# Optimization experiments

Measured on AMD Instinct MI355X. Metric: run time of the kernel, lower is better.

Reference implementation:

```python
import math
import jax, jax.numpy as jnp
from jax import lax

D_MODEL = 4096
BATCH = 4
SEQ = 2048
DEPTH = 1
DEC_BATCH = 128
DEC_SEQ = 1

MIX_WIDTH = 2 * D_MODEL
SSD_WIDTH = MIX_WIDTH // 2
GDN_WIDTH = MIX_WIDTH - SSD_WIDTH
SSD_HEAD_DIM = 64
SSD_HEADS = SSD_WIDTH // SSD_HEAD_DIM
SSD_GROUPS = 8
SSD_HPG = SSD_HEADS // SSD_GROUPS
SSD_STATE = 128
SSD_CONV_DIM = SSD_WIDTH + 2 * SSD_GROUPS * SSD_STATE
GDN_HEAD_DIM = 128
GDN_HEADS = GDN_WIDTH // GDN_HEAD_DIM
GDN_QK_WIDTH = GDN_HEADS * GDN_HEAD_DIM
GDN_CONV_DIM = 2 * GDN_QK_WIDTH + GDN_WIDTH
CONV_K = 4
CHUNK = 64
D_IN_PROJ = SSD_WIDTH + SSD_CONV_DIM + SSD_HEADS + GDN_CONV_DIM + GDN_WIDTH + 2 * GDN_HEADS
ALPHA = (2 * DEPTH) ** 0.25
DEEPNORM_BETA = (8 * DEPTH) ** -0.25
NORM_EPS = 1e-6


def _split_points():
    sizes = [SSD_WIDTH, SSD_CONV_DIM, SSD_HEADS, GDN_CONV_DIM, GDN_WIDTH, GDN_HEADS, GDN_HEADS]
    pts, acc = [], 0
    for s in sizes[:-1]:
        acc += s
        pts.append(acc)
    return pts


def _causal_conv_silu(u, prev, w, b):
    L = u.shape[1]
    full = jnp.concatenate([prev.astype(u.dtype), u], axis=1)
    acc = full[:, 0:L] * w[0]
    for j in range(1, CONV_K):
        acc = acc + full[:, j:j + L] * w[j]
    if b is not None:
        acc = acc + b
    return jax.nn.silu(acc), full[:, L:]


def _to_chunks(a, q, nc):
    pad = nc * q - a.shape[1]
    a = jnp.pad(a, [(0, 0), (0, pad)] + [(0, 0)] * (a.ndim - 2))
    a = a.reshape((a.shape[0], nc, q) + a.shape[2:])
    return jnp.moveaxis(a, 1, 0)


def _from_chunks(ys, L):
    ys = jnp.moveaxis(ys, 0, 1)
    return ys.reshape((ys.shape[0], -1) + ys.shape[3:])[:, :L]


def _ssd_scan(xdt, dA, Bm, Cm, h0):
    L = xdt.shape[1]
    q = min(CHUNK, L)
    nc = -(-L // q)
    tri = jnp.tril(jnp.ones((q, q), bool))[None, :, :, None, None]

    def step(h, inp):
        xdt_c, dA_c, B_c, C_c = inp
        cum = jnp.cumsum(dA_c, axis=1)
        decay = jnp.exp(jnp.where(tri, cum[:, :, None] - cum[:, None, :], -jnp.inf))
        cb = jnp.einsum('btgn,bsgn->btsg', C_c, B_c)
        y = jnp.einsum('btsg,btsgh,bsghp->btghp', cb, decay, xdt_c)
        y = y + jnp.einsum('btgn,bghpn->btghp', C_c, h) * jnp.exp(cum)[..., None]
        last = cum[:, -1]
        w_s = jnp.exp(last[:, None] - cum)
        h = h * jnp.exp(last)[..., None, None] + jnp.einsum('bsgn,bsgh,bsghp->bghpn', B_c, w_s, xdt_c)
        return h, y

    hT, ys = lax.scan(step, h0, (_to_chunks(xdt, q, nc), _to_chunks(dA, q, nc),
                                 _to_chunks(Bm, q, nc), _to_chunks(Cm, q, nc)))
    return _from_chunks(ys, L), hT


def _gdn_scan(qh, kh, vh, g, beta, S0):
    L = qh.shape[1]
    q = min(CHUNK, L)
    nc = -(-L // q)
    tri = jnp.tril(jnp.ones((q, q), bool))
    tri_strict = jnp.tril(jnp.ones((q, q), bool), -1)
    eye = jnp.eye(q, dtype=jnp.float32)

    def step(S, inp):
        q_c, k_c, v_c, g_c, b_c = inp
        cum = jnp.cumsum(g_c, axis=1)
        cum_h = jnp.moveaxis(cum, 1, 2)
        b_h = jnp.moveaxis(b_c, 1, 2)
        decay = jnp.exp(jnp.where(tri, cum_h[..., :, None] - cum_h[..., None, :], -jnp.inf))
        kk = jnp.einsum('bthd,bshd->bhts', k_c, k_c)
        M = jnp.where(tri_strict, kk * decay * b_h[..., :, None], 0.0) + eye
        v_beta = jnp.einsum('bthd,bth->bhtd', v_c, b_c)
        k_beta = jnp.einsum('bthd,bth->bhtd', k_c, b_c * jnp.exp(cum))
        U = lax.linalg.triangular_solve(M, v_beta, left_side=True, lower=True)
        W = lax.linalg.triangular_solve(M, k_beta, left_side=True, lower=True)
        v_new = U - jnp.einsum('bhtk,bhkv->bhtv', W, S)
        qk = jnp.einsum('bthd,bshd->bhts', q_c, k_c) * decay
        o = (jnp.einsum('bthk,bhkv->bthv', q_c * jnp.exp(cum)[..., None], S)
             + jnp.einsum('bhts,bhsv->bthv', qk, v_new))
        last = cum_h[..., -1]
        S = (S * jnp.exp(last)[..., None, None]
             + jnp.einsum('bshk,bhs,bhsv->bhkv', k_c, jnp.exp(last[..., None] - cum_h), v_new))
        return S, o

    ST, os_ = lax.scan(step, S0, (_to_chunks(qh, q, nc), _to_chunks(kh, q, nc), _to_chunks(vh, q, nc),
                                  _to_chunks(g, q, nc), _to_chunks(beta, q, nc)))
    return _from_chunks(os_, L), ST


def _rms(x):
    return x * lax.rsqrt(jnp.mean(x * x, axis=-1, keepdims=True) + NORM_EPS)


def _l2norm(x):
    return x * lax.rsqrt(jnp.sum(x * x, axis=-1, keepdims=True) + NORM_EPS)


def _layernorm(x, g, b):
    xf = x.astype(jnp.float32)
    mu = jnp.mean(xf, axis=-1, keepdims=True)
    xc = xf - mu
    var = jnp.mean(xc * xc, axis=-1, keepdims=True)
    return (xc * lax.rsqrt(var + 1e-5) * g + b).astype(x.dtype)


def _layer(x, h_ssd, conv_ssd, s_gdn, conv_gdn, w_in, ssd_conv_w, ssd_conv_b, ssd_dt_bias, ssd_a_log,
           ssd_d, ssd_norm_w, gdn_conv_w, gdn_dt_bias, gdn_a_log, gdn_norm_w, w_out, ln_g, ln_b):
    f32 = jnp.float32
    Bsz, L, _ = x.shape
    proj = x @ w_in
    z_s, xbc, dt_raw, qkv, z_g, b_raw, a_raw = jnp.split(proj, _split_points(), axis=-1)

    xbc, conv_ssd_new = _causal_conv_silu(xbc, conv_ssd, ssd_conv_w, ssd_conv_b)
    xs, Bm, Cm = jnp.split(xbc.astype(f32), [SSD_WIDTH, SSD_WIDTH + SSD_GROUPS * SSD_STATE], axis=-1)
    xs = xs.reshape(Bsz, L, SSD_GROUPS, SSD_HPG, SSD_HEAD_DIM)
    Bm = Bm.reshape(Bsz, L, SSD_GROUPS, SSD_STATE)
    Cm = Cm.reshape(Bsz, L, SSD_GROUPS, SSD_STATE)
    dt = jax.nn.softplus(dt_raw.astype(f32) + ssd_dt_bias).reshape(Bsz, L, SSD_GROUPS, SSD_HPG)
    A = -jnp.exp(ssd_a_log.astype(f32)).reshape(SSD_GROUPS, SSD_HPG)
    h0 = h_ssd.astype(f32).reshape(Bsz, SSD_GROUPS, SSD_HPG, SSD_HEAD_DIM, SSD_STATE)
    y, h_new = _ssd_scan(xs * dt[..., None], dt * A, Bm, Cm, h0)
    y = y + xs * ssd_d.astype(f32).reshape(SSD_GROUPS, SSD_HPG)[..., None]
    u = y.reshape(Bsz, L, SSD_WIDTH) * jax.nn.silu(z_s.astype(f32))
    y_ssd = _rms(u.reshape(Bsz, L, SSD_GROUPS, -1)).reshape(Bsz, L, SSD_WIDTH) * ssd_norm_w

    qkv, conv_gdn_new = _causal_conv_silu(qkv, conv_gdn, gdn_conv_w, None)
    qg, kg, vg = jnp.split(qkv.astype(f32), [GDN_QK_WIDTH, 2 * GDN_QK_WIDTH], axis=-1)
    qg = _l2norm(qg.reshape(Bsz, L, GDN_HEADS, GDN_HEAD_DIM)) * (GDN_HEAD_DIM ** -0.5)
    kg = _l2norm(kg.reshape(Bsz, L, GDN_HEADS, GDN_HEAD_DIM))
    vg = vg.reshape(Bsz, L, GDN_HEADS, GDN_HEAD_DIM)
    beta = jax.nn.sigmoid(b_raw.astype(f32))
    g = -jnp.exp(gdn_a_log.astype(f32)) * jax.nn.softplus(a_raw.astype(f32) + gdn_dt_bias)
    o, s_new = _gdn_scan(qg, kg, vg, g, beta, s_gdn.astype(f32))
    zg = jax.nn.silu(z_g.astype(f32)).reshape(Bsz, L, GDN_HEADS, GDN_HEAD_DIM)
    y_gdn = (_rms(o) * gdn_norm_w * zg).reshape(Bsz, L, GDN_WIDTH)

    mix = jnp.concatenate([y_ssd, y_gdn], axis=-1).astype(x.dtype)
    out = mix @ w_out
    x_new = _layernorm(ALPHA * x + out, ln_g, ln_b)
    h_new = h_new.reshape(Bsz, SSD_HEADS, SSD_HEAD_DIM, SSD_STATE)
    return x_new, h_new, conv_ssd_new, s_new, conv_gdn_new


def setup_inputs(seed: int = 0) -> dict:
    key = jax.random.key(seed)
    ks = jax.random.split(key, 24)
    f32 = jnp.float32

    def nrm(k, shape, s):
        return s * jax.random.normal(k, shape, f32)

    def dt_bias(k, n):
        dt = jnp.exp(jax.random.uniform(k, (DEPTH, n), f32, math.log(1e-3), math.log(1e-1)))
        return dt + jnp.log(-jnp.expm1(-dt))

    def a_log(k, n):
        return jnp.log(jax.random.uniform(k, (DEPTH, n), f32, 1.0, 16.0))

    return {
        'x_prompt': nrm(ks[0], (BATCH, SEQ, D_MODEL), 1.0),
        'x_sample': nrm(ks[1], (DEC_BATCH, DEC_SEQ, D_MODEL), 1.0),
        'state_ssd': nrm(ks[2], (DEPTH, DEC_BATCH, SSD_HEADS, SSD_HEAD_DIM, SSD_STATE), 0.5),
        'state_ssd_conv': nrm(ks[3], (DEPTH, DEC_BATCH, CONV_K - 1, SSD_CONV_DIM), 1.0),
        'state_gdn': nrm(ks[4], (DEPTH, DEC_BATCH, GDN_HEADS, GDN_HEAD_DIM, GDN_HEAD_DIM), GDN_HEAD_DIM ** -0.5),
        'state_gdn_conv': nrm(ks[5], (DEPTH, DEC_BATCH, CONV_K - 1, GDN_CONV_DIM), 1.0),
        'w_in': nrm(ks[6], (DEPTH, D_MODEL, D_IN_PROJ), D_MODEL ** -0.5),
        'ssd_conv_w': nrm(ks[7], (DEPTH, CONV_K, SSD_CONV_DIM), CONV_K ** -0.5),
        'ssd_conv_b': nrm(ks[8], (DEPTH, SSD_CONV_DIM), 0.02),
        'ssd_dt_bias': dt_bias(ks[9], SSD_HEADS),
        'ssd_a_log': a_log(ks[10], SSD_HEADS),
        'ssd_d': 1.0 + nrm(ks[11], (DEPTH, SSD_HEADS), 0.1),
        'ssd_norm_w': 1.0 + nrm(ks[12], (DEPTH, SSD_WIDTH), 0.1),
        'gdn_conv_w': nrm(ks[13], (DEPTH, CONV_K, GDN_CONV_DIM), CONV_K ** -0.5),
        'gdn_dt_bias': dt_bias(ks[14], GDN_HEADS),
        'gdn_a_log': a_log(ks[15], GDN_HEADS),
        'gdn_norm_w': 1.0 + nrm(ks[16], (DEPTH, GDN_HEAD_DIM), 0.1),
        'w_out': nrm(ks[17], (DEPTH, MIX_WIDTH, D_MODEL), DEEPNORM_BETA * MIX_WIDTH ** -0.5),
        'ln_g': 1.0 + nrm(ks[18], (DEPTH, D_MODEL), 0.1),
        'ln_b': nrm(ks[19], (DEPTH, D_MODEL), 0.02),
    }


def reference(x_prompt, x_sample, state_ssd, state_ssd_conv, state_gdn, state_gdn_conv, w_in, ssd_conv_w,
              ssd_conv_b, ssd_dt_bias, ssd_a_log, ssd_d, ssd_norm_w, gdn_conv_w, gdn_dt_bias, gdn_a_log,
              gdn_norm_w, w_out, ln_g, ln_b):
    bp = x_prompt.shape[0]
    hp, hs = x_prompt, x_sample
    p_ssd, p_ssd_conv, p_gdn, p_gdn_conv = [], [], [], []
    s_ssd, s_ssd_conv, s_gdn, s_gdn_conv = [], [], [], []
    for l in range(DEPTH):
        wl = (w_in[l], ssd_conv_w[l], ssd_conv_b[l], ssd_dt_bias[l], ssd_a_log[l], ssd_d[l], ssd_norm_w[l],
              gdn_conv_w[l], gdn_dt_bias[l], gdn_a_log[l], gdn_norm_w[l], w_out[l], ln_g[l], ln_b[l])
        hp, a1, a2, a3, a4 = _layer(
            hp,
            jnp.zeros((bp, SSD_HEADS, SSD_HEAD_DIM, SSD_STATE), jnp.float32),
            jnp.zeros((bp, CONV_K - 1, SSD_CONV_DIM), x_prompt.dtype),
            jnp.zeros((bp, GDN_HEADS, GDN_HEAD_DIM, GDN_HEAD_DIM), jnp.float32),
            jnp.zeros((bp, CONV_K - 1, GDN_CONV_DIM), x_prompt.dtype),
            *wl)
        p_ssd.append(a1); p_ssd_conv.append(a2); p_gdn.append(a3); p_gdn_conv.append(a4)
        hs, b1, b2, b3, b4 = _layer(hs, state_ssd[l], state_ssd_conv[l], state_gdn[l], state_gdn_conv[l], *wl)
# ... rest of the reference not shown
```

## Files before the change

kernel.hip:

```cpp
#include <hip/hip_runtime.h>
#include <cstdio>
#include <cstdint>

#ifndef PROBE_REP
#define PROBE_REP 0
#endif
#ifndef MK_FUSED
#define MK_FUSED 1
#endif

#define LAS __attribute__((address_space(3)))
typedef unsigned short bf16_t;
typedef short bf16x8 __attribute__((ext_vector_type(8)));
typedef float f32x4 __attribute__((ext_vector_type(4)));
typedef float f32x2v __attribute__((ext_vector_type(2)));
typedef unsigned u32x4 __attribute__((ext_vector_type(4)));
typedef unsigned u32x2 __attribute__((ext_vector_type(2)));

constexpr int DM = 4096, NTP = 8192, NTS = 128, NTOK = 8320, MPAD = 8448;
constexpr int NPROJ = 26752, P_LD = 26624, NPAD = 26880, MIXW = 8192, G_LD = 256;
constexpr int C_ZS = 0, C_XBC = 4096, C_QKV = 10240, C_ZG = 22528;
constexpr float ALPHA = 1.189207115002721f;
constexpr int LDS_BYTES = 163840;
constexpr int LDS_MISC = LDS_BYTES - 64;

constexpr size_t OFF_BAR = 0;
constexpr size_t OFF_XB  = 16384;
constexpr size_t OFF_WB  = OFF_XB  + (size_t)MPAD * DM * 2;
constexpr size_t OFF_WOB = OFF_WB  + (size_t)NPAD * DM * 2;
constexpr size_t OFF_P   = OFF_WOB + (size_t)DM * MIXW * 2;
constexpr size_t OFF_G32 = OFF_P   + (size_t)MPAD * P_LD * 2;
constexpr size_t OFF_MIX = OFF_G32 + (size_t)MPAD * G_LD * 4;
constexpr size_t OFF_U32 = OFF_MIX + (size_t)MPAD * MIXW * 2;
constexpr size_t OFF_R   = OFF_U32 + (size_t)MPAD * DM * 4;
constexpr size_t WS_END  = OFF_R   + (size_t)MPAD * DM * 4;
constexpr int QCTR_WORD = 3584;

constexpr size_t O_YP = 0;
constexpr size_t O_YS = O_YP + (size_t)NTP * DM;
constexpr size_t O_SSD_P = O_YS + (size_t)NTS * DM;
constexpr size_t O_SSDC_P = O_SSD_P + (size_t)4 * 64 * 64 * 128;
constexpr size_t O_GDN_P = O_SSDC_P + (size_t)4 * 3 * 6144;
constexpr size_t O_GDNC_P = O_GDN_P + (size_t)4 * 32 * 128 * 128;
constexpr size_t O_SSD_S = O_GDNC_P + (size_t)4 * 3 * 12288;
constexpr size_t O_SSDC_S = O_SSD_S + (size_t)128 * 64 * 64 * 128;
constexpr size_t O_GDN_S = O_SSDC_S + (size_t)128 * 3 * 6144;
constexpr size_t O_GDNC_S = O_GDN_S + (size_t)128 * 32 * 128 * 128;

struct Params {
    const float* x_prompt; const float* x_sample; const float* state_ssd; const float* state_ssd_conv; const float* state_gdn; const float* state_gdn_conv;
    const float* w_in; const float* ssd_conv_w; const float* ssd_conv_b; const float* ssd_dt_bias; const float* ssd_a_log; const float* ssd_d; const float* ssd_norm_w;
    const float* gdn_conv_w; const float* gdn_dt_bias; const float* gdn_a_log; const float* gdn_norm_w; const float* w_out; const float* ln_g; const float* ln_b;
    float* out; unsigned char* ws;
};

__device__ __forceinline__ unsigned cvt_pk_bf16(float lo, float hi) { unsigned r; asm volatile("v_cvt_pk_bf16_f32 %0, %1, %2" : "=v"(r) : "v"(lo), "v"(hi)); return r; }
__device__ __forceinline__ float bf2f(bf16_t v) { return __uint_as_float(((unsigned)v) << 16); }
__device__ __forceinline__ bf16_t f2bf(float f) { unsigned u = __float_as_uint(f); u += 0x7FFFu + ((u >> 16) & 1u); return (bf16_t)(u >> 16); }
__device__ __forceinline__ float silu_f(float x) { return x / (1.f + __expf(-x)); }
__device__ __forceinline__ float sigmoid_f(float x) { return 1.f / (1.f + __expf(-x)); }
__device__ __forceinline__ float softplus_f(float x) { return x > 20.f ? x : log1pf(expf(x)); }
__device__ __forceinline__ f32x4 ldbf4(const bf16_t* p) { const u32x2 v = *(const u32x2*)p; f32x4 r; r[0] = __uint_as_float(v[0] << 16); r[1] = __uint_as_float(v[0] & 0xffff0000u); r[2] = __uint_as_float(v[1] << 16); r[3] = __uint_as_float(v[1] & 0xffff0000u); return r; }
__device__ __forceinline__ int opaque_tid() { int t = threadIdx.x; asm volatile("" : "+v"(t)); return t; }
__device__ __forceinline__ float wave_sum(float v) {
#pragma unroll
    for (int m = 32; m >= 1; m >>= 1) v += __shfl_xor(v, m);
    return v;
}

#define XB_TMO      128
#define XB_XCNT(j)  (256  + 64 * (j))
#define XB_XSUB(j)  (1280 + 64 * (j))
#define XB_XGEN(j)  (2304 + 64 * (j))
#define XB_TOP      3328
#define XB_TOPGEN   3392
#define XCD_BAR_WORDS 3456
#define XB_SPIN_CAP (1u << 18)
__device__ __forceinline__ unsigned xb_ld(unsigned* p)              { return __hip_atomic_load(p, __ATOMIC_RELAXED, __HIP_MEMORY_SCOPE_AGENT); }
// ... 45 lines not shown
            __builtin_amdgcn_fence(__ATOMIC_ACQUIRE, "agent");
            asm volatile("s_waitcnt vmcnt(0)" ::: "memory");
        }
    }
    __syncthreads();
}

namespace pg8 {
constexpr int BM = 256, BK = 64, HALF = 128, HTB = HALF * BK * 2, STAGE_BYTES = 8 * HTB, NXCD = 8, WGM = 8;
__host__ __device__ __forceinline__ int lds_byte(int r, int c) { const int st = (r >> 4) * 2 + (c >> 5), rr = r & 15, cc = c & 31, ob = rr * 64 + cc * 2; return st * 1024 + (ob ^ (((ob >> 9) & 1) << 5)); }
__host__ __device__ __forceinline__ void stage_rc(int b, int& R, int& C) { const int st = b / 1024, sb = b % 1024, swz = sb ^ (((sb >> 9) & 1) << 5); R = (st >> 1) * 16 + swz / 64; C = (st & 1) * 32 + (swz % 64) / 2; }
__host__ __device__ __forceinline__ int perm32(int rho) { const int n = rho >> 4, i = rho & 15; return 8 * (i >> 2) + 4 * n + (i & 3); }
struct Unit { int pm, pn; };
struct Gemm { const bf16_t* A; const bf16_t* Bt; int M, N, K; };
struct StaticOrder {
    int nM, nN, nwg, G, c;
    __host__ __device__ void init(int M, int N, int G_, int c_) { nM = M / BM; nN = N / BM; nwg = nM * nN; G = G_; c = c_; }
    __host__ __device__ bool next(int i, Unit& u) const {
        const long L = (long)i * G + c; if (L >= nwg) return false;
        int wgid = (int)L; { const int q = nwg / NXCD, r = nwg % NXCD, xcd = wgid % NXCD, off = wgid / NXCD; wgid = (xcd < r ? xcd * (q + 1) : r * (q + 1) + (xcd - r) * q) + off; }
        const int nig = WGM * nN, gid = wgid / nig, fm = gid * WGM, gsz = (nM - fm) < WGM ? (nM - fm) : WGM;
        u.pm = fm + ((wgid % nig) % gsz); u.pn = (wgid % nig) / gsz; return true;
    }
    __device__ __forceinline__ void a_ready(const Unit&) const {}
    __device__ __forceinline__ void done(const Unit&) const {}
};

struct EpiProj {
    static constexpr bool PERM = true, AFTER_DRAIN = false;
    bf16_t* P; float* G;
    __device__ __forceinline__ void operator()(const f32x4 (&acc)[2][2][4][2], const Unit& u, int wr, int wc, int fr, int fq) const {
        const int row0 = u.pm * BM + wr * 64 + fr;
        if (u.pn < 104) {
            const int col0 = u.pn * BM + wc * 32 + 8 * fq;
#pragma unroll
            for (int ai = 0; ai < 2; ++ai)
#pragma unroll
// ... 8 lines not shown
#pragma unroll
                for (int m = 0; m < 4; ++m) { float* rowp = G + (size_t)(row0 + ai * HALF + m * 16) * G_LD + wc * 32 + 8 * fq;
                    *(f32x4*)(rowp) = acc[ai][0][m][0]; *(f32x4*)(rowp + 4) = acc[ai][0][m][1]; }
        }
    }
};
struct EpiOut {
    static constexpr bool PERM = false, AFTER_DRAIN = false;
    float* R; const float* xp; const float* xs;
    __device__ __forceinline__ void operator()(const f32x4 (&acc)[2][2][4][2], const Unit& u, int wr, int wc, int fr, int fq) const {
        const int row0 = u.pm * BM + wr * 64 + fr, col0 = u.pn * BM + wc * 32 + 4 * fq;
#pragma unroll
        for (int ai = 0; ai < 2; ++ai)
#pragma unroll
            for (int m = 0; m < 4; ++m) { const int r = row0 + ai * HALF + m * 16;
                if (r < NTOK) { const float* xr = r < NTP ? xp + (size_t)r * DM : xs + (size_t)(r - NTP) * DM; float* rr = R + (size_t)r * DM;
#pragma unroll
                    for (int bj = 0; bj < 2; ++bj)
#pragma unroll
                        for (int n = 0; n < 2; ++n) { const int c = col0 + bj * HALF + n * 16; const f32x4 xv = *(const f32x4*)(xr + c); *(f32x4*)(rr + c) = acc[ai][bj][m][n] + ALPHA * xv; } } }
    }
};

template <class Epi, class Sched, bool ALIGN_EPI = false, bool SP2 = false>
__device__ __forceinline__ void gemm_phase(LAS unsigned char* lds, const Gemm g, const Sched& S, const Epi& E) {
    const int tid = threadIdx.x, wid = __builtin_amdgcn_readfirstlane(tid >> 6), lane = tid & 63, wr = wid >> 2, wc = wid & 3, fr = lane & 15, fq = lane >> 4;
    const int K = g.K, nt = K / BK;
    unsigned voffA[2], voffB[2];
#pragma unroll
    for (int i = 0; i < 2; ++i) { int R, C; stage_rc(tid * 16 + i * 8192, R, C); const int Rb = Epi::PERM ? ((R & ~31) + perm32(R & 31)) : R;
        voffA[i] = (unsigned)(R * K + C) * 2u; voffB[i] = (unsigned)(Rb * K + C) * 2u; }
    const size_t kstep = (size_t)(BK * 2);
    const size_t hstep = (size_t)HALF * K * 2;
    const size_t tstep = 2 * hstep;
    const unsigned ldsw = (unsigned)wid * 1024u;
    const int aoff = lds_byte(wr * 64 + fr, fq * 8), boff = lds_byte(wc * 32 + fr, fq * 8);
#define PG8_SA(b, h) (((b) * 2 + (h)) * HTB)
#define PG8_SB(b, h) ((4 + (b) * 2 + (h)) * HTB)
#define PG8_STAGE(bufoff, gbase, voff) do { _Pragma("unroll") for (int _i = 0; _i < 2; ++_i) \
        __builtin_amdgcn_global_load_lds((const unsigned*)((const char*)(gbase) + (voff)[_i]), (LAS unsigned*)(lds + (bufoff) + ldsw + _i * 8192), 16, 0, 0); } while (0)
#define PG8_LDA(dst, b, h) do { _Pragma("unroll") for (int m = 0; m < 4; ++m) _Pragma("unroll") for (int k = 0; k < 2; ++k) dst[m][k] = *(const LAS bf16x8*)(lds + PG8_SA(b, h) + aoff + m * 2048 + k * 1024); } while (0)
#define PG8_LDB(dst, b, h) do { _Pragma("unroll") for (int n = 0; n < 2; ++n) _Pragma("unroll") for (int k = 0; k < 2; ++k) dst[n][k] = *(const LAS bf16x8*)(lds + PG8_SB(b, h) + boff + n * 2048 + k * 1024); } while (0)
#define PG8_MMA(ai, bj, At, Bt) do { __builtin_amdgcn_s_setprio(1); _Pragma("unroll") for (int m = 0; m < 4; ++m) _Pragma("unroll") for (int n = 0; n < 2; ++n) _Pragma("unroll") for (int k = 0; k < 2; ++k) \
        acc[ai][bj][m][n] = __builtin_amdgcn_mfma_f32_16x16x32_bf16(Bt[n][k], At[m][k], acc[ai][bj][m][n], 0, 0, 0); __builtin_amdgcn_s_setprio(0); } while (0)
#define PG8_WAIT_V(n) asm volatile("s_waitcnt vmcnt(" #n ")" ::: "memory")
#define PG8_WAIT_L(n) asm volatile("s_waitcnt lgkmcnt(" #n ")" ::: "memory")
#define PG8_BAR __builtin_amdgcn_s_barrier()
// ... 80 lines not shown
    if constexpr (!ALIGN_EPI) { if (wr == 0) PG8_BAR; }
    PG8_BAR;
#undef PG8_SA
#undef PG8_SB
#undef PG8_STAGE
#undef PG8_LDA
#undef PG8_LDB
#undef PG8_MMA
#undef PG8_WAIT_V
#undef PG8_WAIT_L
#undef PG8_BAR
#undef PG8_SCHED
}
}

template <bool REMAP>
__device__ __forceinline__ void tconv(const float* __restrict__ src, int ldsrc, bf16_t* __restrict__ dst, int K, int ntn, LAS unsigned char* lds) {
    LAS unsigned* T = (LAS unsigned*)lds;
    const int tid = threadIdx.x, nkt = K / 128, total = nkt * ntn;
    for (int tile = blockIdx.x; tile < total; tile += gridDim.x) {
        const int nt = tile / nkt, kt = tile - nt * nkt, n0 = nt * 64, k0 = kt * 128;
        int on0 = n0; bool zero = false;
        if (REMAP) { if (n0 < 10240) on0 = n0; else if (n0 < 26624) on0 = n0 + 64; else if (n0 < 26688) on0 = n0 - 26624 + 10240; else if (n0 < 26752) on0 = n0; else zero = true; }
#pragma unroll
        for (int i = 0; i < 2; ++i) {
            const int rp = (tid >> 4) + 32 * i, c4 = tid & 15;
            f32x4 v0 = (f32x4){0.f, 0.f, 0.f, 0.f}, v1 = v0;
            if (!zero) { const float* s = src + (size_t)(k0 + 2 * rp) * ldsrc + on0 + c4 * 4; v0 = *(const f32x4*)s; v1 = *(const f32x4*)(s + ldsrc); }
#pragma unroll
            for (int j = 0; j < 4; ++j) T[(c4 * 4 + j) * 65 + rp] = cvt_pk_bf16(v0[j], v1[j]);
        }
        __syncthreads();
#pragma unroll
        for (int i = 0; i < 2; ++i) {
            const int n = (tid >> 4) + 32 * i, kc = tid & 15;
            u32x4 v; v[0] = T[n * 65 + kc * 4]; v[1] = T[n * 65 + kc * 4 + 1]; v[2] = T[n * 65 + kc * 4 + 2]; v[3] = T[n * 65 + kc * 4 + 3];
            *(u32x4*)(dst + (size_t)(n0 + n) * K + k0 + kc * 8) = v;
        }
        __syncthreads();
    }
}
__device__ __forceinline__ void phase_convert(const Params& p, LAS unsigned char* lds) {
    bf16_t* Xb = (bf16_t*)(p.ws + OFF_XB);
    const size_t n8 = (size_t)MPAD * DM / 8;
    for (size_t i = (size_t)blockIdx.x * 512 + threadIdx.x; i < n8; i += (size_t)gridDim.x * 512) {
        const size_t e = i * 8; const int row = (int)(e / DM);
        f32x4 a = (f32x4){0.f, 0.f, 0.f, 0.f}, b = a;
        if (row < NTP) { a = *(const f32x4*)(p.x_prompt + e); b = *(const f32x4*)(p.x_prompt + e + 4); }
        else if (row < NTOK) { const size_t e2 = e - (size_t)NTP * DM; a = *(const f32x4*)(p.x_sample + e2); b = *(const f32x4*)(p.x_sample + e2 + 4); }
        u32x4 o; o[0] = cvt_pk_bf16(a[0], a[1]); o[1] = cvt_pk_bf16(a[2], a[3]); o[2] = cvt_pk_bf16(b[0], b[1]); o[3] = cvt_pk_bf16(b[2], b[3]);
        *(u32x4*)(Xb + e) = o;
    }
    { u32x4* mz = (u32x4*)((bf16_t*)(p.ws + OFF_MIX) + (size_t)NTOK * MIXW); const size_t nz = (size_t)(MPAD - NTOK) * MIXW / 8;
      for (size_t i = (size_t)blockIdx.x * 512 + threadIdx.x; i < nz; i += (size_t)gridDim.x * 512) mz[i] = (u32x4){0u, 0u, 0u, 0u}; }
    tconv<true>(p.w_in, NPROJ, (bf16_t*)(p.ws + OFF_WB), DM, NPAD / 64, lds);
    tconv<false>(p.w_out, DM, (bf16_t*)(p.ws + OFF_WOB), MIXW, DM / 64, lds);
}

constexpr int N_GDN_P = 128, N_SSD_P = 128, N_GDN_S = 4096, N_SSD_S = 8192, N_ITEMS = N_GDN_P + N_SSD_P + N_GDN_S + N_SSD_S;
constexpr int GA_LD = 388, GO_LD = 132, SA_LD = 324, SY_LD = 68;

template <bool SAMPLE>
__device__ __forceinline__ void gdn_item(const Params& p, LAS unsigned char* lds, const int b, const int h) {
    LAS float* act = (LAS float*)lds;
    LAS float* tok = (LAS float*)(lds + 64 * GA_LD * 4);
    LAS float* obuf = (LAS float*)(lds + 64 * GA_LD * 4 + 1024);
    const bf16_t* P = (const bf16_t*)(p.ws + OFF_P); const float* G = (const float*)(p.ws + OFF_G32); bf16_t* MIX = (bf16_t*)(p.ws + OFF_MIX);
    const int tid = opaque_tid(), w = tid >> 6, lane = tid & 63, dgrp = lane >> 4, ecol = w * 16 + (lane & 15);
    float s[32];
    if (SAMPLE) { const float* S0 = p.state_gdn + (size_t)(b * 32 + h) * 16384;
#pragma unroll
// ... 49 lines not shown
#pragma unroll
            for (int i = 0; i < 8; ++i) { const f32x4 qv = *(LAS f32x4*)(ar + dgrp * 32 + i * 4); qq[4 * i] = qv[0]; qq[4 * i + 1] = qv[1]; qq[4 * i + 2] = qv[2]; qq[4 * i + 3] = qv[3]; }
            float o = 0.f;
#pragma unroll
            for (int i = 0; i < 32; ++i) { s[i] = eg * s[i] + kk[i] * vnew; o += qq[i] * s[i]; }
            o += __shfl_xor(o, 16); o += __shfl_xor(o, 32);
            if (dgrp == 0) obuf[t * GO_LD + ecol] = o;
        }
        __syncthreads();
#pragma unroll 1
        for (int r = 0; r < 8; ++r) { const int t = w * 8 + r; if (t < T) {
            const float o0 = obuf[t * GO_LD + lane], o1 = obuf[t * GO_LD + 64 + lane];
            const float rs = rsqrtf(wave_sum(o0 * o0 + o1 * o1) * (1.f / 128.f) + 1e-6f);
            const size_t row = rowbase + t0 + t;
            const float z0 = bf2f(P[row * P_LD + C_ZG + h * 128 + lane]), z1 = bf2f(P[row * P_LD + C_ZG + h * 128 + 64 + lane]);
            MIX[row * MIXW + 4096 + h * 128 + lane] = f2bf(o0 * rs * p.gdn_norm_w[lane] * silu_f(z0));
            MIX[row * MIXW + 4096 + h * 128 + 64 + lane] = f2bf(o1 * rs * p.gdn_norm_w[64 + lane] * silu_f(z1)); } }
        __syncthreads();
    }
    float* So = p.out + (SAMPLE ? O_GDN_S : O_GDN_P) + (size_t)(b * 32 + h) * 16384;
#pragma unroll
    for (int i = 0; i < 32; ++i) So[(dgrp * 32 + i) * 128 + ecol] = s[i];
}

template <bool SAMPLE>
__device__ __forceinline__ void ssd_item(const Params& p, LAS unsigned char* lds, const int b, const int h) {
    LAS float* act = (LAS float*)lds;
    LAS float* tok = (LAS float*)(lds + 64 * SA_LD * 4);
    LAS float* ybuf = (LAS float*)(lds + 64 * SA_LD * 4 + 1024);
    const bf16_t* P = (const bf16_t*)(p.ws + OFF_P); const float* G = (const float*)(p.ws + OFF_G32); float* U = (float*)(p.ws + OFF_U32);
    const int tid = opaque_tid(), w = tid >> 6, lane = tid & 63, pp = w * 8 + (lane >> 3), nch = lane & 7, g = h >> 3;
    float hs[16];
// ... 291 lines not shown
            for (int it = 0; it < 2; ++it) { const int idx = tid + it * 512, t = idx >> 4, e8 = (idx & 15) * 8;
                const u32x4 ov = *(const LAS u32x4*)(lds + GL_OB + (t * 136 + e8) * 2);
                float o[8];
#pragma unroll
                for (int k = 0; k < 4; ++k) { o[2 * k] = blo(ov[k]); o[2 * k + 1] = bhi(ov[k]); }
                float ss = 0.f;
#pragma unroll
                for (int k = 0; k < 8; ++k) ss += o[k] * o[k];
                ss += __shfl_xor(ss, 1); ss += __shfl_xor(ss, 2); ss += __shfl_xor(ss, 4); ss += __shfl_xor(ss, 8);
                const float rs = rsqrtf(ss * (1.f / 128.f) + 1e-6f);
                const f32x4 n0 = *(const f32x4*)(p.gdn_norm_w + e8), n1 = *(const f32x4*)(p.gdn_norm_w + e8 + 4);
                u32x4 res;
#pragma unroll
                for (int k = 0; k < 4; ++k) { const float za = blo(zreg[it][k]), zb = bhi(zreg[it][k]); const float na = k < 2 ? n0[2 * k] : n1[2 * k - 4], nb = k < 2 ? n0[2 * k + 1] : n1[2 * k - 3];
                    res[k] = pk_bf16(o[2 * k] * rs * na * silu_f(za), o[2 * k + 1] * rs * nb * silu_f(zb)); }
                *(u32x4*)(MIX + (rowbase + t0 + t) * MIXW + 4096 + h * 128 + e8) = res; }
        }
    }
    {
        const int tid = opaque_tid(), w = tid >> 6, lane = tid & 63, r = lane & 15, q = lane >> 4, E = w * 16 + r;
        float* So = p.out + O_GDN_P + (size_t)(b * 32 + h) * 16384 + (4 * q) * 128 + E;
#pragma unroll
        for (int j = 0; j < 8; ++j)
#pragma unroll
            for (int reg = 0; reg < 4; ++reg) So[(16 * j + reg) * 128] = Sacc[j][reg];
    }
}

constexpr int SL_RAW = 0, SL_CA = 52224, SL_BA = 69632, SL_BAT = 87040, SL_XST = 105472, SL_CB = 123904, SL_TOK = 133120, SL_LAST = 135168, SL_YB = 135232, SL_WTS = 152640, SL_BIAS = 158784;
__device__ __forceinline__ void ssd_chunk_item(const Params& p, LAS unsigned char* lds, const int b, const int g, const int hp) {
    const bf16_t* P = (const bf16_t*)(p.ws + OFF_P); const float* G = (const float*)(p.ws + OFF_G32); float* Uo = (float*)(p.ws + OFF_U32);
// ... 140 lines not shown
                const u32x4 yv = *(const LAS u32x4*)(lds + SL_YB + (t * 136 + e8) * 2);
                f32x4 o0, o1;
                o0[0] = blo(yv[0]) * silu_f(blo(zreg[it][0])); o0[1] = bhi(yv[0]) * silu_f(bhi(zreg[it][0])); o0[2] = blo(yv[1]) * silu_f(blo(zreg[it][1])); o0[3] = bhi(yv[1]) * silu_f(bhi(zreg[it][1]));
                o1[0] = blo(yv[2]) * silu_f(blo(zreg[it][2])); o1[1] = bhi(yv[2]) * silu_f(bhi(zreg[it][2])); o1[2] = blo(yv[3]) * silu_f(blo(zreg[it][3])); o1[3] = bhi(yv[3]) * silu_f(bhi(zreg[it][3]));
                float* up = Uo + (rowbase + t0 + t) * DM + h0 * 64 + e8; *(f32x4*)up = o0; *(f32x4*)(up + 4) = o1; }
        }
    }
    {
        const int tid = opaque_tid(), w = tid >> 6, lane = tid & 63, r = lane & 15, q = lane >> 4, hl = w >> 2, Pc = (w & 3) * 16 + r;
        float* Ho = p.out + O_SSD_P + ((size_t)(b * 64 + h0 + hl) * 64 + Pc) * 128 + 4 * q;
#pragma unroll
        for (int j = 0; j < 8; ++j) *(f32x4*)(Ho + 16 * j) = Hacc[j];
    }
}

__device__ __forceinline__ void phase_scan(const Params& p, LAS unsigned char* lds, const int qword = QCTR_WORD, const int item0 = 0) {
    LAS int* qslot = (LAS int*)(lds + LDS_MISC + 16);
    unsigned* qctr = (unsigned*)(p.ws + OFF_BAR) + qword;
    for (;;) {
        __syncthreads();
        if (threadIdx.x == 0) *qslot = item0 + (int)__hip_atomic_fetch_add(qctr, 1u, __ATOMIC_RELAXED, __HIP_MEMORY_SCOPE_AGENT);
        __syncthreads();
        const int item = __builtin_amdgcn_readfirstlane(*qslot);
        if (item >= N_ITEMS) break;
        if (item < N_GDN_P) gdn_chunk_item(p, lds, item >> 5, item & 31);
        else if (item < N_GDN_P + N_SSD_P) { const int i = item - N_GDN_P; ssd_chunk_item(p, lds, i >> 5, (i >> 2) & 7, i & 3); }
        else if (item < N_GDN_P + N_SSD_P + N_GDN_S) { const int i = item - N_GDN_P - N_SSD_P; gdn_item<true>(p, lds, i >> 5, i & 31); }
        else { const int i = item - N_GDN_P - N_SSD_P - N_GDN_S; ssd_item<true>(p, lds, i >> 6, i & 63); }
    }
}

__device__ __forceinline__ void phase_ssdnorm(const Params& p) {
    const float* U = (const float*)(p.ws + OFF_U32); bf16_t* MIX = (bf16_t*)(p.ws + OFF_MIX);
    const int lane = threadIdx.x & 63, gw = blockIdx.x * 8 + (threadIdx.x >> 6), nw = gridDim.x * 8;
    for (int it = gw; it < NTOK * 8; it += nw) {
        const int row = it >> 3, g = it & 7; const size_t off = (size_t)row * DM + g * 512 + lane * 8;
        const f32x4 a = *(const f32x4*)(U + off), b = *(const f32x4*)(U + off + 4);
        const float ss = wave_sum(a[0] * a[0] + a[1] * a[1] + a[2] * a[2] + a[3] * a[3] + b[0] * b[0] + b[1] * b[1] + b[2] * b[2] + b[3] * b[3]);
        const float rs = rsqrtf(ss * (1.f / 512.f) + 1e-6f);
        const f32x4 wa = *(const f32x4*)(p.ssd_norm_w + g * 512 + lane * 8), wb = *(const f32x4*)(p.ssd_norm_w + g * 512 + lane * 8 + 4);
        u32x4 o; o[0] = cvt_pk_bf16(a[0] * rs * wa[0], a[1] * rs * wa[1]); o[1] = cvt_pk_bf16(a[2] * rs * wa[2], a[3] * rs * wa[3]);
        o[2] = cvt_pk_bf16(b[0] * rs * wb[0], b[1] * rs * wb[1]); o[3] = cvt_pk_bf16(b[2] * rs * wb[2], b[3] * rs * wb[3]);
        *(u32x4*)(MIX + (size_t)row * MIXW + g * 512 + lane * 8) = o;
    }
}

__device__ __forceinline__ void phase_ln(const Params& p) {
    const float* R = (const float*)(p.ws + OFF_R);
    const int lane = threadIdx.x & 63, gw = blockIdx.x * 8 + (threadIdx.x >> 6), nw = gridDim.x * 8;
    for (int row = gw; row < NTOK; row += nw) {
        const float* rr = R + (size_t)row * DM;
        f32x4 v[16]; float sum = 0.f;
#pragma unroll
        for (int i = 0; i < 16; ++i) { v[i] = *(const f32x4*)(rr + (i * 64 + lane) * 4); sum += v[i][0] + v[i][1] + v[i][2] + v[i][3]; }
        const float mu = wave_sum(sum) * (1.f / 4096.f);
        float sq = 0.f;
#pragma unroll
        for (int i = 0; i < 16; ++i) { v[i] = v[i] - mu; sq += v[i][0] * v[i][0] + v[i][1] * v[i][1] + v[i][2] * v[i][2] + v[i][3] * v[i][3]; }
        const float rs = rsqrtf(wave_sum(sq) * (1.f / 4096.f) + 1e-5f);
        float* o = p.out + (row < NTP ? O_YP + (size_t)row * DM : O_YS + (size_t)(row - NTP) * DM);
#pragma unroll
        for (int i = 0; i < 16; ++i) { const int c = (i * 64 + lane) * 4; const f32x4 gg = *(const f32x4*)(p.ln_g + c), bb = *(const f32x4*)(p.ln_b + c);
            *(f32x4*)(o + c) = v[i] * rs * gg + bb; }
    }
}

template <int PH>
__global__ __launch_bounds__(512, 2) void mk_fwd(Params p) {
    extern __shared__ __attribute__((aligned(16))) unsigned char smem[];
    LAS unsigned char* lds = (LAS unsigned char*)smem;
    XcdBarrier bar;
    if (PH < 0) {
        if (threadIdx.x == 0) *(LAS u32x4*)(lds + LDS_MISC) = (u32x4){0u, 0u, 0u, 0u};
        __syncthreads();
        bar = xcd_barrier_post((unsigned*)(p.ws + OFF_BAR), (volatile LAS unsigned*)(lds + LDS_MISC));
    }
    if (PH < 0 || PH == 0) { phase_convert(p, lds); if (PROBE_REP == 1) { __syncthreads(); phase_convert(p, lds); } }
    if (PH < 0) xcd_barrier(bar);
    if (PH < 0 || PH == 1) {
        pg8::Gemm g{(const bf16_t*)(p.ws + OFF_XB), (const bf16_t*)(p.ws + OFF_WB), MPAD, NPAD, DM};
        pg8::StaticOrder S; S.init(MPAD, NPAD, (int)gridDim.x, (int)blockIdx.x);
        pg8::EpiProj E{(bf16_t*)(p.ws + OFF_P), (float*)(p.ws + OFF_G32)};
        pg8::gemm_phase<pg8::EpiProj, pg8::StaticOrder, true, true>(lds, g, S, E);
        if (PROBE_REP == 2) { __syncthreads(); pg8::gemm_phase<pg8::EpiProj, pg8::StaticOrder, true, true>(lds, g, S, E); }
    }
    if (PH < 0) xcd_barrier(bar);
    if (PH < 0 || PH == 2) { phase_scan(p, lds); if (PROBE_REP == 3) phase_scan(p, lds, QCTR_WORD + 64, 0); if (PROBE_REP == 4) phase_scan(p, lds, QCTR_WORD + 64, N_GDN_P + N_SSD_P); }
    if (PH < 0) xcd_barrier(bar);
    if (PH < 0 || PH == 3) phase_ssdnorm(p);
    if (PH < 0) xcd_barrier(bar);
    if (PH < 0 || PH == 4) {
        pg8::Gemm g{(const bf16_t*)(p.ws + OFF_MIX), (const bf16_t*)(p.ws + OFF_WOB), MPAD, DM, MIXW};
        pg8::StaticOrder S; S.init(MPAD, DM, (int)gridDim.x, (int)blockIdx.x);
        pg8::EpiOut E{(float*)(p.ws + OFF_R), p.x_prompt, p.x_sample};
        pg8::gemm_phase<pg8::EpiOut, pg8::StaticOrder, true, true>(lds, g, S, E);
        if (PROBE_REP == 5) { __syncthreads(); pg8::gemm_phase<pg8::EpiOut, pg8::StaticOrder, true, true>(lds, g, S, E); }
    }
    if (PH < 0) xcd_barrier(bar);
    if (PH < 0 || PH == 5) phase_ln(p);
}

template <int PH> static void launch_phase(const Params& p, int grid, hipStream_t stream) {
    static bool attr = false;
    if (!attr) { (void)hipFuncSetAttribute((const void*)mk_fwd<PH>, hipFuncAttributeMaxDynamicSharedMemorySize, LDS_BYTES); attr = true; }
    hipLaunchKernelGGL((mk_fwd<PH>), dim3(grid), dim3(512), LDS_BYTES, stream, p);
}

extern "C" void kernel_launch(void* const* d_in, const int* in_sizes, int n_in, void* d_out, int out_size, void* d_ws, size_t ws_size, hipStream_t stream) {
// ... 20 lines not shown
```

Measured before the change: 3.205 ms.

## Pre-tile GEMM operands, swap in-proj tile order, split-K sample out-projection

Converted activations, weights and the mixer output are now stored in a pre-swizzled 128x64 tiled layout, so GEMM loads become contiguous tile copies instead of strided row gathers. The input-projection tile order swaps M and N traversal. The 128 decode-token rows of the output projection get their own split-K GEMM that writes 16 partial sums, which the LayerNorm phase adds up together with ALPHA*x. The large output GEMM now covers only the prompt rows. This adds partial-sum workspace traffic and changes addressing across several phases.

```diff
diff --git a/kernel.hip b/kernel.hip
--- a/kernel.hip
+++ b/kernel.hip
@@ -33,7 +33,8 @@
 constexpr size_t OFF_MIX = OFF_G32 + (size_t)MPAD * G_LD * 4;
 constexpr size_t OFF_U32 = OFF_MIX + (size_t)MPAD * MIXW * 2;
 constexpr size_t OFF_R   = OFF_U32 + (size_t)MPAD * DM * 4;
-constexpr size_t WS_END  = OFF_R   + (size_t)MPAD * DM * 4;
+constexpr size_t OFF_RPART = OFF_R + (size_t)MPAD * DM * 4;
+constexpr size_t WS_END  = OFF_RPART + (size_t)16 * NTS * DM * 4;
 constexpr int QCTR_WORD = 3584;
 
 constexpr size_t O_YP = 0;
@@ -62,6 +63,10 @@
 __device__ __forceinline__ float softplus_f(float x) { return x > 20.f ? x : log1pf(expf(x)); }
 __device__ __forceinline__ f32x4 ldbf4(const bf16_t* p) { const u32x2 v = *(const u32x2*)p; f32x4 r; r[0] = __uint_as_float(v[0] << 16); r[1] = __uint_as_float(v[0] & 0xffff0000u); r[2] = __uint_as_float(v[1] << 16); r[3] = __uint_as_float(v[1] & 0xffff0000u); return r; }
 __device__ __forceinline__ int opaque_tid() { int t = threadIdx.x; asm volatile("" : "+v"(t)); return t; }
+__device__ __forceinline__ size_t tiled_off(int row, int col, int K) {
+    const int r = row & 127, c = col & 63, st = (r >> 4) * 2 + (c >> 5), ob = (r & 15) * 64 + (c & 31) * 2;
+    return ((size_t)(row >> 7) * (K >> 6) + (col >> 6)) * 8192 + ((st * 1024 + (ob ^ (((ob >> 9) & 1) << 5))) >> 1);
+}
 __device__ __forceinline__ float wave_sum(float v) {
 #pragma unroll
     for (int m = 32; m >= 1; m >>= 1) v += __shfl_xor(v, m);
@@ -137,13 +142,14 @@
 struct Unit { int pm, pn; };
 struct Gemm { const bf16_t* A; const bf16_t* Bt; int M, N, K; };
 struct StaticOrder {
-    int nM, nN, nwg, G, c;
-    __host__ __device__ void init(int M, int N, int G_, int c_) { nM = M / BM; nN = N / BM; nwg = nM * nN; G = G_; c = c_; }
+    int nM, nN, nwg, G, c; bool swapmn;
+    __host__ __device__ void init(int M, int N, int G_, int c_, bool sw = false) { swapmn = sw; nM = (sw ? N : M) / BM; nN = (sw ? M : N) / BM; nwg = nM * nN; G = G_; c = c_; }
     __host__ __device__ bool next(int i, Unit& u) const {
         const long L = (long)i * G + c; if (L >= nwg) return false;
         int wgid = (int)L; { const int q = nwg / NXCD, r = nwg % NXCD, xcd = wgid % NXCD, off = wgid / NXCD; wgid = (xcd < r ? xcd * (q + 1) : r * (q + 1) + (xcd - r) * q) + off; }
         const int nig = WGM * nN, gid = wgid / nig, fm = gid * WGM, gsz = (nM - fm) < WGM ? (nM - fm) : WGM;
-        u.pm = fm + ((wgid % nig) % gsz); u.pn = (wgid % nig) / gsz; return true;
+        const int a = fm + ((wgid % nig) % gsz), b = (wgid % nig) / gsz;
+        u.pm = swapmn ? b : a; u.pn = swapmn ? a : b; return true;
     }
     __device__ __forceinline__ void a_ready(const Unit&) const {}
     __device__ __forceinline__ void done(const Unit&) const {}
@@ -182,7 +188,7 @@
         for (int ai = 0; ai < 2; ++ai)
 #pragma unroll
             for (int m = 0; m < 4; ++m) { const int r = row0 + ai * HALF + m * 16;
-                if (r < NTOK) { const float* xr = r < NTP ? xp + (size_t)r * DM : xs + (size_t)(r - NTP) * DM; float* rr = R + (size_t)r * DM;
+                { const float* xr = xp + (size_t)r * DM; float* rr = R + (size_t)r * DM;
 #pragma unroll
                     for (int bj = 0; bj < 2; ++bj)
 #pragma unroll
@@ -196,9 +202,8 @@
     const int K = g.K, nt = K / BK;
     unsigned voffA[2], voffB[2];
 #pragma unroll
-    for (int i = 0; i < 2; ++i) { int R, C; stage_rc(tid * 16 + i * 8192, R, C); const int Rb = Epi::PERM ? ((R & ~31) + perm32(R & 31)) : R;
-        voffA[i] = (unsigned)(R * K + C) * 2u; voffB[i] = (unsigned)(Rb * K + C) * 2u; }
-    const size_t kstep = (size_t)(BK * 2);
+    for (int i = 0; i < 2; ++i) { voffA[i] = (unsigned)(tid * 16 + i * 8192); voffB[i] = voffA[i]; }
+    const size_t kstep = (size_t)(HTB);
     const size_t hstep = (size_t)HALF * K * 2;
     const size_t tstep = 2 * hstep;
     const unsigned ldsw = (unsigned)wid * 1024u;
@@ -309,7 +314,7 @@
 }
 }
 
-template <bool REMAP>
+template <bool REMAP, bool PERM>
 __device__ __forceinline__ void tconv(const float* __restrict__ src, int ldsrc, bf16_t* __restrict__ dst, int K, int ntn, LAS unsigned char* lds) {
     LAS unsigned* T = (LAS unsigned*)lds;
     const int tid = threadIdx.x, nkt = K / 128, total = nkt * ntn;
@@ -330,7 +335,9 @@
         for (int i = 0; i < 2; ++i) {
             const int n = (tid >> 4) + 32 * i, kc = tid & 15;
             u32x4 v; v[0] = T[n * 65 + kc * 4]; v[1] = T[n * 65 + kc * 4 + 1]; v[2] = T[n * 65 + kc * 4 + 2]; v[3] = T[n * 65 + kc * 4 + 3];
-            *(u32x4*)(dst + (size_t)(n0 + n) * K + k0 + kc * 8) = v;
+            int nn = n0 + n;
+            if (PERM) { const int x = nn & 31; nn = (nn & ~31) + 16 * ((x >> 2) & 1) + 4 * (x >> 3) + (x & 3); }
+            *(u32x4*)(dst + tiled_off(nn, k0 + kc * 8, K)) = v;
         }
         __syncthreads();
     }
@@ -344,12 +351,12 @@
         if (row < NTP) { a = *(const f32x4*)(p.x_prompt + e); b = *(const f32x4*)(p.x_prompt + e + 4); }
         else if (row < NTOK) { const size_t e2 = e - (size_t)NTP * DM; a = *(const f32x4*)(p.x_sample + e2); b = *(const f32x4*)(p.x_sample + e2 + 4); }
         u32x4 o; o[0] = cvt_pk_bf16(a[0], a[1]); o[1] = cvt_pk_bf16(a[2], a[3]); o[2] = cvt_pk_bf16(b[0], b[1]); o[3] = cvt_pk_bf16(b[2], b[3]);
-        *(u32x4*)(Xb + e) = o;
+        *(u32x4*)(Xb + tiled_off(row, (int)(e - (size_t)row * DM), DM)) = o;
     }
     { u32x4* mz = (u32x4*)((bf16_t*)(p.ws + OFF_MIX) + (size_t)NTOK * MIXW); const size_t nz = (size_t)(MPAD - NTOK) * MIXW / 8;
       for (size_t i = (size_t)blockIdx.x * 512 + threadIdx.x; i < nz; i += (size_t)gridDim.x * 512) mz[i] = (u32x4){0u, 0u, 0u, 0u}; }
-    tconv<true>(p.w_in, NPROJ, (bf16_t*)(p.ws + OFF_WB), DM, NPAD / 64, lds);
-    tconv<false>(p.w_out, DM, (bf16_t*)(p.ws + OFF_WOB), MIXW, DM / 64, lds);
+    tconv<true, true>(p.w_in, NPROJ, (bf16_t*)(p.ws + OFF_WB), DM, NPAD / 64, lds);
+    tconv<false, false>(p.w_out, DM, (bf16_t*)(p.ws + OFF_WOB), MIXW, DM / 64, lds);
 }
 
 constexpr int N_GDN_P = 128, N_SSD_P = 128, N_GDN_S = 4096, N_SSD_S = 8192, N_ITEMS = N_GDN_P + N_SSD_P + N_GDN_S + N_SSD_S;
@@ -429,8 +436,8 @@
             const float rs = rsqrtf(wave_sum(o0 * o0 + o1 * o1) * (1.f / 128.f) + 1e-6f);
             const size_t row = rowbase + t0 + t;
             const float z0 = bf2f(P[row * P_LD + C_ZG + h * 128 + lane]), z1 = bf2f(P[row * P_LD + C_ZG + h * 128 + 64 + lane]);
-            MIX[row * MIXW + 4096 + h * 128 + lane] = f2bf(o0 * rs * p.gdn_norm_w[lane] * silu_f(z0));
-            MIX[row * MIXW + 4096 + h * 128 + 64 + lane] = f2bf(o1 * rs * p.gdn_norm_w[64 + lane] * silu_f(z1)); } }
+            MIX[tiled_off((int)row, 4096 + h * 128 + lane, MIXW)] = f2bf(o0 * rs * p.gdn_norm_w[lane] * silu_f(z0));
+            MIX[tiled_off((int)row, 4096 + h * 128 + 64 + lane, MIXW)] = f2bf(o1 * rs * p.gdn_norm_w[64 + lane] * silu_f(z1)); } }
         __syncthreads();
     }
     float* So = p.out + (SAMPLE ? O_GDN_S : O_GDN_P) + (size_t)(b * 32 + h) * 16384;
@@ -752,7 +759,7 @@
 #pragma unroll
                 for (int k = 0; k < 4; ++k) { const float za = blo(zreg[it][k]), zb = bhi(zreg[it][k]); const float na = k < 2 ? n0[2 * k] : n1[2 * k - 4], nb = k < 2 ? n0[2 * k + 1] : n1[2 * k - 3];
                     res[k] = pk_bf16(o[2 * k] * rs * na * silu_f(za), o[2 * k + 1] * rs * nb * silu_f(zb)); }
-                *(u32x4*)(MIX + (rowbase + t0 + t) * MIXW + 4096 + h * 128 + e8) = res; }
+                *(u32x4*)(MIX + tiled_off((int)(rowbase + t0 + t), 4096 + h * 128 + e8, MIXW)) = res; }
         }
     }
     {
@@ -923,7 +930,7 @@
     }
 }
 
-__device__ __forceinline__ void phase_scan(const Params& p, LAS unsigned char* lds, const int qword = QCTR_WORD, const int item0 = 0) {
+__device__ __forceinline__ void phase_scan(const Params& p, LAS unsigned char* lds, const int qword = QCTR_WORD, const int item0 = 0, const int item_end = N_ITEMS) {
     LAS int* qslot = (LAS int*)(lds + LDS_MISC + 16);
     unsigned* qctr = (unsigned*)(p.ws + OFF_BAR) + qword;
     for (;;) {
@@ -931,12 +938,56 @@
         if (threadIdx.x == 0) *qslot = item0 + (int)__hip_atomic_fetch_add(qctr, 1u, __ATOMIC_RELAXED, __HIP_MEMORY_SCOPE_AGENT);
         __syncthreads();
         const int item = __builtin_amdgcn_readfirstlane(*qslot);
-        if (item >= N_ITEMS) break;
+        if (item >= item_end) break;
         if (item < N_GDN_P) gdn_chunk_item(p, lds, item >> 5, item & 31);
         else if (item < N_GDN_P + N_SSD_P) { const int i = item - N_GDN_P; ssd_chunk_item(p, lds, i >> 5, (i >> 2) & 7, i & 3); }
         else if (item < N_GDN_P + N_SSD_P + N_GDN_S) { const int i = item - N_GDN_P - N_SSD_P; gdn_item<true>(p, lds, i >> 5, i & 31); }
         else { const int i = item - N_GDN_P - N_SSD_P - N_GDN_S; ssd_item<true>(p, lds, i >> 6, i & 63); }
     }
+}
+
+__device__ __forceinline__ void phase_outproj_sample(const Params& p, LAS unsigned char* lds) {
+    const int tid = threadIdx.x, wid = __builtin_amdgcn_readfirstlane(tid >> 6), lane = tid & 63, wr = wid >> 2, wc = wid & 3, fr = lane & 15, fq = lane >> 4;
+    const int aoff = pg8::lds_byte(wr * 64 + fr, fq * 8), boff = pg8::lds_byte((wc & 1) * 64 + fr, fq * 8) + 16384 + (wc >> 1) * 16384;
+    for (int u = blockIdx.x; u < 256; u += gridDim.x) {
+        const int pn = u & 15, ks = u >> 4;
+        const char* gA = (const char*)(p.ws + OFF_MIX) + ((size_t)64 * 128 + ks * 8) * 16384;
+        const char* gB0 = (const char*)(p.ws + OFF_WOB) + ((size_t)(2 * pn) * 128 + ks * 8) * 16384; const char* gB1 = gB0 + (size_t)128 * 16384;
+#define OS_ISSUE(kt, st) do { _Pragma("unroll") for (int pc = 0; pc < 6; ++pc) { const char* s_ = (pc < 2 ? gA : (pc < 4 ? gB0 : gB1)) + (size_t)(kt) * 16384 + (pc & 1) * 8192 + tid * 16; \
+            __builtin_amdgcn_global_load_lds((const unsigned*)s_, (LAS unsigned*)(lds + (st) * 49152 + pc * 8192 + wid * 1024), 16, 0, 0); } } while (0)
+        f32x4 acc[4][4];
+#pragma unroll
+        for (int m = 0; m < 4; ++m)
+#pragma unroll
+            for (int n = 0; n < 4; ++n) acc[m][n] = (f32x4){0.f, 0.f, 0.f, 0.f};
+        OS_ISSUE(0, 0); OS_ISSUE(1, 1); OS_ISSUE(2, 2);
+#pragma unroll
+        for (int kt = 0; kt < 8; ++kt) {
+            if (kt <= 5) asm volatile("s_waitcnt vmcnt(12)" ::: "memory"); else if (kt == 6) asm volatile("s_waitcnt vmcnt(6)" ::: "memory"); else asm volatile("s_waitcnt vmcnt(0)" ::: "memory");
+            __builtin_amdgcn_s_barrier(); asm volatile("" ::: "memory");
+            const LAS unsigned char* sb = lds + (kt % 3) * 49152;
+            bf16x8 af[4][2], bfr[4][2];
+#pragma unroll
+            for (int m = 0; m < 4; ++m)
+#pragma unroll
+                for (int k = 0; k < 2; ++k) { af[m][k] = *(const LAS bf16x8*)(sb + aoff + m * 2048 + k * 1024); bfr[m][k] = *(const LAS bf16x8*)(sb + boff + m * 2048 + k * 1024); }
+#pragma unroll
+            for (int m = 0; m < 4; ++m)
+#pragma unroll
+                for (int n = 0; n < 4; ++n)
+#pragma unroll
+                    for (int k = 0; k < 2; ++k) acc[m][n] = __builtin_amdgcn_mfma_f32_16x16x32_bf16(bfr[n][k], af[m][k], acc[m][n], 0, 0, 0);
+            asm volatile("s_waitcnt lgkmcnt(0)" ::: "memory"); __builtin_amdgcn_s_barrier(); asm volatile("" ::: "memory");
+            if (kt + 3 < 8) OS_ISSUE(kt + 3, kt % 3);
+        }
+#undef OS_ISSUE
+        float* Rp = (float*)(p.ws + OFF_RPART) + ((size_t)ks * NTS + wr * 64 + fr) * DM + pn * 256 + wc * 64 + 4 * fq;
+#pragma unroll
+        for (int m = 0; m < 4; ++m)
+#pragma unroll
+            for (int n = 0; n < 4; ++n) *(f32x4*)(Rp + (size_t)(m * 16) * DM + n * 16) = acc[m][n];
+    }
+    __syncthreads();
 }
 
 __device__ __forceinline__ void phase_ssdnorm(const Params& p) {
@@ -950,7 +1001,7 @@
         const f32x4 wa = *(const f32x4*)(p.ssd_norm_w + g * 512 + lane * 8), wb = *(const f32x4*)(p.ssd_norm_w + g * 512 + lane * 8 + 4);
         u32x4 o; o[0] = cvt_pk_bf16(a[0] * rs * wa[0], a[1] * rs * wa[1]); o[1] = cvt_pk_bf16(a[2] * rs * wa[2], a[3] * rs * wa[3]);
         o[2] = cvt_pk_bf16(b[0] * rs * wb[0], b[1] * rs * wb[1]); o[3] = cvt_pk_bf16(b[2] * rs * wb[2], b[3] * rs * wb[3]);
-        *(u32x4*)(MIX + (size_t)row * MIXW + g * 512 + lane * 8) = o;
+        *(u32x4*)(MIX + tiled_off(row, g * 512 + lane * 8, MIXW)) = o;
     }
 }
 
@@ -960,8 +1011,20 @@
     for (int row = gw; row < NTOK; row += nw) {
         const float* rr = R + (size_t)row * DM;
         f32x4 v[16]; float sum = 0.f;
-#pragma unroll
-        for (int i = 0; i < 16; ++i) { v[i] = *(const f32x4*)(rr + (i * 64 + lane) * 4); sum += v[i][0] + v[i][1] + v[i][2] + v[i][3]; }
+        if (row < NTP) {
+#pragma unroll
+            for (int i = 0; i < 16; ++i) v[i] = *(const f32x4*)(rr + (i * 64 + lane) * 4);
+        } else {
+            const float* xr = p.x_sample + (size_t)(row - NTP) * DM; const float* pr = (const float*)(p.ws + OFF_RPART) + (size_t)(row - NTP) * DM;
+#pragma unroll
+            for (int i = 0; i < 16; ++i) v[i] = ALPHA * *(const f32x4*)(xr + (i * 64 + lane) * 4);
+#pragma unroll 1
+            for (int ks = 0; ks < 16; ++ks) {
+#pragma unroll
+                for (int i = 0; i < 16; ++i) v[i] += *(const f32x4*)(pr + (size_t)ks * NTS * DM + (i * 64 + lane) * 4); }
+        }
+#pragma unroll
+        for (int i = 0; i < 16; ++i) sum += v[i][0] + v[i][1] + v[i][2] + v[i][3];
         const float mu = wave_sum(sum) * (1.f / 4096.f);
         float sq = 0.f;
 #pragma unroll
@@ -988,19 +1051,20 @@
     if (PH < 0) xcd_barrier(bar);
     if (PH < 0 || PH == 1) {
         pg8::Gemm g{(const bf16_t*)(p.ws + OFF_XB), (const bf16_t*)(p.ws + OFF_WB), MPAD, NPAD, DM};
-        pg8::StaticOrder S; S.init(MPAD, NPAD, (int)gridDim.x, (int)blockIdx.x);
+        pg8::StaticOrder S; S.init(MPAD, NPAD, (int)gridDim.x, (int)blockIdx.x, true);
         pg8::EpiProj E{(bf16_t*)(p.ws + OFF_P), (float*)(p.ws + OFF_G32)};
         pg8::gemm_phase<pg8::EpiProj, pg8::StaticOrder, true, true>(lds, g, S, E);
         if (PROBE_REP == 2) { __syncthreads(); pg8::gemm_phase<pg8::EpiProj, pg8::StaticOrder, true, true>(lds, g, S, E); }
     }
     if (PH < 0) xcd_barrier(bar);
-    if (PH < 0 || PH == 2) { phase_scan(p, lds); if (PROBE_REP == 3) phase_scan(p, lds, QCTR_WORD + 64, 0); if (PROBE_REP == 4) phase_scan(p, lds, QCTR_WORD + 64, N_GDN_P + N_SSD_P); }
+    if (PH < 0 || PH == 2) { phase_scan(p, lds); if (PROBE_REP == 3) phase_scan(p, lds, QCTR_WORD + 64, 0); if (PROBE_REP == 4) phase_scan(p, lds, QCTR_WORD + 64, N_GDN_P + N_SSD_P); if (PROBE_REP == 6) phase_scan(p, lds, QCTR_WORD + 64, 0, N_GDN_P); if (PROBE_REP == 7) phase_scan(p, lds, QCTR_WORD + 64, N_GDN_P, N_GDN_P + N_SSD_P); }
     if (PH < 0) xcd_barrier(bar);
     if (PH < 0 || PH == 3) phase_ssdnorm(p);
     if (PH < 0) xcd_barrier(bar);
     if (PH < 0 || PH == 4) {
-        pg8::Gemm g{(const bf16_t*)(p.ws + OFF_MIX), (const bf16_t*)(p.ws + OFF_WOB), MPAD, DM, MIXW};
-        pg8::StaticOrder S; S.init(MPAD, DM, (int)gridDim.x, (int)blockIdx.x);
+        phase_outproj_sample(p, lds);
+        pg8::Gemm g{(const bf16_t*)(p.ws + OFF_MIX), (const bf16_t*)(p.ws + OFF_WOB), NTP, DM, MIXW};
+        pg8::StaticOrder S; S.init(NTP, DM, (int)gridDim.x, (int)blockIdx.x);
         pg8::EpiOut E{(float*)(p.ws + OFF_R), p.x_prompt, p.x_sample};
         pg8::gemm_phase<pg8::EpiOut, pg8::StaticOrder, true, true>(lds, g, S, E);
         if (PROBE_REP == 5) { __syncthreads(); pg8::gemm_phase<pg8::EpiOut, pg8::StaticOrder, true, true>(lds, g, S, E); }
```

Measured after the change: 3.101 ms. 1.03x faster.
